# Kernel optimization log

Measured on AMD Instinct MI355X. Metric: run time of the kernel, lower is better.

Reference implementation:

```python
"""Hybrid autoregressive decoder trunk: DEPTH layers of
  x = x + 1/2 * SwiGLU_1(RMSNorm(x))                         (macaron half-step before mixing)
  u = RMSNorm(x); z = u @ W_in   (columns partitioned among pooling, GLA, SSM and the 3 branch gates)
  y_pool = causal multi-scale pooling mixer (4 channel groups, trailing windows 2/4/8/16)
  y_gla  = chunked gated linear attention (4 heads, low-rank forget gate, output gate)
  y_ssm  = S5-style complex-diagonal SSM (groups of 16 channels, 64 complex states each) + GLU
  x = x + (sum_b sigmoid(gate_b(u)) * (y_b @ W_br[b])) @ W_out
  x = x + 1/2 * SwiGLU_2(RMSNorm(x))                         (macaron half-step after mixing)
followed by one final RMSNorm.
Input x: (BATCH, SEQ, D_MODEL) float32; output: (BATCH, SEQ, D_MODEL).
"""
import jax
import jax.numpy as jnp
from jax import lax
import numpy as np

D_MODEL = 2048
BATCH = 4
SEQ = 4096
DEPTH = 2

D_FF = ((8 * D_MODEL // 3 + 255) // 256) * 256
EPS = 1e-6
POOL_WIDTH = D_MODEL // 4
POOL_WINDOWS = (2, 4, 8, 16)
POOL_GROUP = POOL_WIDTH // len(POOL_WINDOWS)
GLA_HEADS = 4
GLA_WIDTH = D_MODEL // 2
GLA_DK = GLA_WIDTH // 2 // GLA_HEADS
GLA_DV = GLA_WIDTH // GLA_HEADS
GLA_GATE_RANK = 16
GLA_TAU = 16.0
GLA_CHUNK = 64
SSM_WIDTH = D_MODEL // 4
SSM_GROUP = 16
SSM_GROUPS = SSM_WIDTH // SSM_GROUP
SSM_STATE = 64
DT_MIN = 1e-3
DT_MAX = 1e-1
N_BRANCH = 3
MIX_WIDTH = POOL_WIDTH + GLA_WIDTH + SSM_WIDTH
IN_SIZES = (POOL_WIDTH, GLA_HEADS * GLA_DK, GLA_HEADS * GLA_DK, GLA_WIDTH, GLA_WIDTH,
            GLA_GATE_RANK, SSM_WIDTH, N_BRANCH * D_MODEL)
IN_WIDTH = sum(IN_SIZES)


def rms_norm(x, g):
    xf = x.astype(jnp.float32)
    y = xf * lax.rsqrt(jnp.mean(xf * xf, axis=-1, keepdims=True) + EPS)
    return (y * g.astype(jnp.float32)).astype(x.dtype)


def swiglu(x, w_gate, w_up, w_down):
    return (jax.nn.silu(x @ w_gate) * (x @ w_up)) @ w_down


def split_columns(z):
    idx = np.cumsum(IN_SIZES)[:-1].tolist()
    return jnp.split(z, idx, axis=-1)


def pool_mixer(x, w_group, scale):
    """x: (B,S,POOL_WIDTH). Per group: trailing mean over window w (cumulative-sum form,
    count excludes positions before the sequence start) minus the token, then a per-group
    linear map and a per-channel scale."""
    B, S, _ = x.shape
    xf = x.astype(jnp.float32).reshape(B, S, len(POOL_WINDOWS), POOL_GROUP)
    csum = jnp.cumsum(xf, axis=1)
    pos = jnp.arange(1, S + 1, dtype=jnp.float32)
    means = []
    for i, w in enumerate(POOL_WINDOWS):
        c = csum[:, :, i]
        lagged = jnp.pad(c, ((0, 0), (w, 0), (0, 0)))[:, :S]
        means.append((c - lagged) / jnp.minimum(pos, float(w))[:, None])
    mean = jnp.stack(means, axis=2)
    mixed = jnp.einsum('bsgc,gcd->bsgd', mean - xf, w_group.astype(jnp.float32))
    return (mixed.reshape(B, S, POOL_WIDTH) * scale.astype(jnp.float32)).astype(x.dtype)


def gla_mixer(q, k, v, r, gate_lr, w_gate2, gate_bias, norm_gain):
    """Chunked gated linear attention. q,k: (B,S,H*dk); v,r: (B,S,H*dv); gate_lr: (B,S,rank).
    S_t = diag(alpha_t) S_{t-1} + k_t^T v_t, o_t = q_t S_t, alpha_t = sigmoid(.)^(1/tau)."""
    B, S, _ = q.shape
    H, C = GLA_HEADS, GLA_CHUNK
    N = S // C
    f32 = jnp.float32
    log_a = jax.nn.log_sigmoid((gate_lr @ w_gate2 + gate_bias).astype(f32)) / GLA_TAU

    def chunks(t, d):
        return t.reshape(B, N, C, H, d).transpose(0, 3, 1, 2, 4)

    qc = chunks(q.astype(f32), GLA_DK) * (GLA_DK ** -0.5)
    kc = chunks(k.astype(f32), GLA_DK)
    vc = chunks(v.astype(f32), GLA_DV)
    bc = jnp.cumsum(chunks(log_a, GLA_DK), axis=3)
    b_last = bc[:, :, :, C - 1:C, :]
    b_mid = bc[:, :, :, C // 2 - 1:C // 2, :]
    causal = jnp.tril(jnp.ones((C, C), dtype=bool))
    scores = jnp.einsum('bhnid,bhnjd->bhnij', qc * jnp.exp(bc - b_mid), kc * jnp.exp(b_mid - bc))
    scores = jnp.where(causal, scores, 0.0)
    o_intra = jnp.einsum('bhnij,bhnjv->bhniv', scores, vc)
    q_dec = qc * jnp.exp(bc)
    kv = jnp.einsum('bhncd,bhncv->nbhdv', kc * jnp.exp(b_last - bc), vc)
    chunk_decay = jnp.exp(b_last[:, :, :, 0, :]).transpose(2, 0, 1, 3)

    def step(state, inp):
        dec, kv_n = inp
        return dec[..., None] * state + kv_n, state

    _, states = lax.scan(step, jnp.zeros((B, H, GLA_DK, GLA_DV), f32), (chunk_decay, kv))
    o_inter = jnp.einsum('bhncd,nbhdv->bhncv', q_dec, states)
    o = (o_intra + o_inter).transpose(0, 2, 3, 1, 4).reshape(B, S, H, GLA_DV)
    o = o * lax.rsqrt(jnp.mean(o * o, axis=-1, keepdims=True) + EPS)
    o = o.reshape(B, S, GLA_WIDTH) * norm_gain.astype(f32)
    return (o * jax.nn.silu(r.astype(f32))).astype(q.dtype)


def s5_mixer(x, a_re, a_im, log_dt, b_re, b_im, c_re, c_im, d, w_glu):
    """x: (B,S,SSM_WIDTH). Each group of 16 channels drives one 64-dim complex-diagonal state
    (MIMO). ZOH: A_bar = exp(dt*A), B_bar = (A_bar - 1)/A * B. y = Re(C h) + D x, then GLU."""
    B, S, _ = x.shape
    f32 = jnp.float32
    a_re, a_im = a_re.astype(f32), a_im.astype(f32)
    b_re, b_im = b_re.astype(f32), b_im.astype(f32)
    xf = x.astype(f32)
    xg = xf.reshape(B, S, SSM_GROUPS, SSM_GROUP)
    dt = jnp.exp(log_dt.astype(f32))[:, None]
    mag = jnp.exp(dt * a_re)
    ab_re = mag * jnp.cos(dt * a_im)
    ab_im = mag * jnp.sin(dt * a_im)
    den = a_re * a_re + a_im * a_im
    f_re = ((ab_re - 1.0) * a_re + ab_im * a_im) / den
    f_im = (ab_im * a_re - (ab_re - 1.0) * a_im) / den
    bb_re = f_re[..., None] * b_re - f_im[..., None] * b_im
    bb_im = f_re[..., None] * b_im + f_im[..., None] * b_re
    u_re = jnp.einsum('bsgh,gph->bsgp', xg, bb_re)
    u_im = jnp.einsum('bsgh,gph->bsgp', xg, bb_im)

    def combine(e1, e2):
        a1r, a1i, h1r, h1i = e1
        a2r, a2i, h2r, h2i = e2
        return (a2r * a1r - a2i * a1i, a2r * a1i + a2i * a1r,
                a2r * h1r - a2i * h1i + h2r, a2r * h1i + a2i * h1r + h2i)

    def scan_one(ur, ui):
        ar = jnp.broadcast_to(ab_re, ur.shape)
        ai = jnp.broadcast_to(ab_im, ur.shape)
        _, _, hr, hi = lax.associative_scan(combine, (ar, ai, ur, ui), axis=0)
        return hr, hi

    h_re, h_im = jax.vmap(scan_one)(u_re, u_im)
    y = (jnp.einsum('bsgp,ghp->bsgh', h_re, c_re.astype(f32))
         - jnp.einsum('bsgp,ghp->bsgh', h_im, c_im.astype(f32)))
    y = y.reshape(B, S, SSM_WIDTH) + d.astype(f32) * xf
    y = jax.nn.gelu(y)
    y = y * jax.nn.sigmoid(y @ w_glu.astype(f32))
    return y.astype(x.dtype)


def _normal(key, shape, std):
    return jax.random.normal(key, shape, jnp.float32) * std


def setup_inputs(seed: int = 0) -> dict:
    key = jax.random.key(seed)
    k = jax.random.split(key, 32)
    L, D, F = DEPTH, D_MODEL, D_FF
    G, P, HG = SSM_GROUPS, SSM_STATE, SSM_GROUP
    nq = len(POOL_WINDOWS)
    a_im = jnp.pi * jnp.arange(P, dtype=jnp.float32)
    return {
        'x': _normal(k[0], (BATCH, SEQ, D), 1.0),
        'ffn1_norm': 1.0 + _normal(k[1], (L, D), 0.02),
        'ffn1_w_gate': _normal(k[2], (L, D, F), D ** -0.5),
        'ffn1_w_up': _normal(k[3], (L, D, F), D ** -0.5),
        'ffn1_w_down': _normal(k[4], (L, F, D), F ** -0.5),
        'mix_norm': 1.0 + _normal(k[5], (L, D), 0.02),
        'w_in': _normal(k[6], (L, D, IN_WIDTH), D ** -0.5),
        'pool_w': _normal(k[7], (L, nq, POOL_GROUP, POOL_GROUP), POOL_GROUP ** -0.5),
        'pool_scale': 1.0 + _normal(k[8], (L, POOL_WIDTH), 0.1),
        'gla_w_gate2': _normal(k[9], (L, GLA_GATE_RANK, GLA_HEADS * GLA_DK), GLA_GATE_RANK ** -0.5),
        'gla_gate_bias': _normal(k[10], (L, GLA_HEADS * GLA_DK), 0.01),
        'gla_norm': 1.0 + _normal(k[11], (L, GLA_WIDTH), 0.02),
        'ssm_a_re': -0.5 + _normal(k[12], (L, G, P), 0.01),
        'ssm_a_im': a_im + _normal(k[13], (L, G, P), 0.01),
        'ssm_log_dt': jax.random.uniform(k[14], (L, G), jnp.float32,
                                         float(np.log(DT_MIN)), float(np.log(DT_MAX))),
        'ssm_b_re': _normal(k[15], (L, G, P, HG), (2 * HG) ** -0.5),
        'ssm_b_im': _normal(k[16], (L, G, P, HG), (2 * HG) ** -0.5),
        'ssm_c_re': _normal(k[17], (L, G, HG, P), (2 * P) ** -0.5),
        'ssm_c_im': _normal(k[18], (L, G, HG, P), (2 * P) ** -0.5),
        'ssm_d': _normal(k[19], (L, SSM_WIDTH), 1.0),
        'ssm_w_glu': _normal(k[20], (L, SSM_WIDTH, SSM_WIDTH), SSM_WIDTH ** -0.5),
        'w_branch': _normal(k[21], (L, MIX_WIDTH, D), (MIX_WIDTH // 2) ** -0.5),
        'w_out': _normal(k[22], (L, D, D), D ** -0.5),
        'ffn2_norm': 1.0 + _normal(k[23], (L, D), 0.02),
        'ffn2_w_gate': _normal(k[24], (L, D, F), D ** -0.5),
        'ffn2_w_up': _normal(k[25], (L, D, F), D ** -0.5),
        'ffn2_w_down': _normal(k[26], (L, F, D), F ** -0.5),
        'final_norm': 1.0 + _normal(k[27], (D,), 0.02),
    }


def reference(x, ffn1_norm, ffn1_w_gate, ffn1_w_up, ffn1_w_down, mix_norm, w_in,
              pool_w, pool_scale, gla_w_gate2, gla_gate_bias, gla_norm,
              ssm_a_re, ssm_a_im, ssm_log_dt, ssm_b_re, ssm_b_im, ssm_c_re, ssm_c_im,
              ssm_d, ssm_w_glu, w_branch, w_out,
              ffn2_norm, ffn2_w_gate, ffn2_w_up, ffn2_w_down, final_norm):
    B, S, D = x.shape
    p0, p1 = POOL_WIDTH, POOL_WIDTH + GLA_WIDTH
    for l in range(DEPTH):
        x = x + 0.5 * swiglu(rms_norm(x, ffn1_norm[l]), ffn1_w_gate[l], ffn1_w_up[l], ffn1_w_down[l])
        u = rms_norm(x, mix_norm[l])
        z = u @ w_in[l]
        p_in, q, k, v, r, g_lr, s_in, gate_logits = split_columns(z)
        y_pool = pool_mixer(p_in, pool_w[l], pool_scale[l])
        y_gla = gla_mixer(q, k, v, r, g_lr, gla_w_gate2[l], gla_gate_bias[l], gla_norm[l])
        y_ssm = s5_mixer(s_in, ssm_a_re[l], ssm_a_im[l], ssm_log_dt[l], ssm_b_re[l], ssm_b_im[l],
                         ssm_c_re[l], ssm_c_im[l], ssm_d[l], ssm_w_glu[l])
        gates = jax.nn.sigmoid(gate_logits.astype(jnp.float32)).astype(x.dtype).reshape(B, S, N_BRANCH, D)
        wb = w_branch[l]
        merged = (gates[:, :, 0] * (y_pool @ wb[:p0])
                  + gates[:, :, 1] * (y_gla @ wb[p0:p1])
                  + gates[:, :, 2] * (y_ssm @ wb[p1:]))
        x = x + merged @ w_out[l]
        x = x + 0.5 * swiglu(rms_norm(x, ffn2_norm[l]), ffn2_w_gate[l], ffn2_w_up[l], ffn2_w_down[l])
    return rms_norm(x, final_norm)
```

## Files before the change

### kernel.hip

```cpp
#include <hip/hip_runtime.h>
#include <hip/hip_cooperative_groups.h>
#include <cstdio>
#include <cstdint>
namespace cg = cooperative_groups;

#ifndef MK_MULTI_LAUNCH
#define MK_MULTI_LAUNCH 0
#endif

#define LAS __attribute__((address_space(3)))
typedef unsigned short bf16_t;
typedef short bf16x8 __attribute__((ext_vector_type(8)));
typedef float f32x4 __attribute__((ext_vector_type(4)));
typedef unsigned u32x4 __attribute__((ext_vector_type(4)));
typedef unsigned u32x2 __attribute__((ext_vector_type(2)));

constexpr int T = 16384, DM = 2048, FF = 5632, SEQ = 4096;
constexpr int ZW = 10240;
constexpr int ZC_POOL = 0, ZC_Q = 512, ZC_K = 1024, ZC_V = 1536, ZC_R = 2560, ZC_S = 3584, ZC_G = 4096;
constexpr int YC_GLA = 512, YC_SSM = 1536;
constexpr int INW = 10256;
constexpr float EPS = 1e-6f;

constexpr size_t MiB = 1u << 20;
constexpr size_t WS_RSS = 0;
constexpr size_t WS_BAR = 917504;
constexpr size_t WS_WGT = 1 * MiB;
constexpr size_t WS_L64 = 1 * MiB + 131072;
constexpr size_t WS_GLR = 2 * MiB;
constexpr size_t WS_DEC = 3 * MiB;
constexpr size_t WS_KT = 4 * MiB;
constexpr size_t WS_E = 5 * MiB;
constexpr size_t WS_HC = 9 * MiB;
constexpr size_t WS_MET = 11 * MiB;
constexpr size_t WS_MCT = 19 * MiB;
constexpr size_t WS_YS = 27 * MiB;
constexpr size_t WS_W1U = 43 * MiB, WS_W1D = 87 * MiB, WS_WIN = 109 * MiB, WS_WBR = 149 * MiB, WS_WO = 157 * MiB, WS_WGLU = 165 * MiB;
constexpr size_t WS_W2U = 166 * MiB, WS_W2D = 210 * MiB;
constexpr size_t WS_XB = 232 * MiB, WS_Y = 296 * MiB, WS_MB = 360 * MiB, WS_KV = 424 * MiB, WS_Z = 488 * MiB, WS_END = 808 * MiB;

constexpr int LDS_BYTES = 147456;

__device__ __forceinline__ unsigned f2bf(float f) { unsigned u = __float_as_uint(f); return (u + 0x7fffu + ((u >> 16) & 1u)) >> 16; }
__device__ __forceinline__ float bf2f(unsigned short b) { return __uint_as_float(((unsigned)b) << 16); }
__device__ __forceinline__ unsigned pk2(float lo, float hi) { return f2bf(lo) | (f2bf(hi) << 16); }
__device__ __forceinline__ float bflo(unsigned w) { return __uint_as_float(w << 16); }
__device__ __forceinline__ float bfhi(unsigned w) { return __uint_as_float(w & 0xffff0000u); }
__device__ __forceinline__ float wave_sum(float v) {
#pragma unroll
    for (int o = 1; o < 64; o <<= 1) v += __shfl_xor(v, o);
    return v;
}
__device__ __forceinline__ float sigmoid_f(float x) { return __builtin_amdgcn_rcpf(1.f + __expf(-x)); }
__device__ __forceinline__ float gelu_tanh_f(float x) {
    const float u = 0.7978845608028654f * (x + 0.044715f * x * x * x);
    const float t = 1.f - 2.f * __builtin_amdgcn_rcpf(1.f + __expf(2.f * u));
    return 0.5f * x * (1.f + t);
}
#define LDS_WAIT() asm volatile("s_waitcnt lgkmcnt(0)" ::: "memory")
__device__ __forceinline__ int otid() { int t = threadIdx.x; asm volatile("" : "+v"(t)); return t; }
__device__ __forceinline__ f32x4 mfma16(bf16x8 a, bf16x8 b, f32x4 c) { return __builtin_amdgcn_mfma_f32_16x16x32_bf16(a, b, c, 0, 0, 0); }

namespace pg8 {
constexpr int BM = 256, BK = 64, HALF = 128, HTB = HALF * BK * 2, STAGE_BYTES = 8 * HTB, NXCD = 8, WGM = 8;
__host__ __device__ __forceinline__ int lds_byte(int r, int c) { const int st = (r >> 4) * 2 + (c >> 5), rr = r & 15, cc = c & 31, ob = rr * 64 + cc * 2; return st * 1024 + (ob ^ (((ob >> 9) & 1) << 5)); }
__host__ __device__ __forceinline__ void stage_rc(int b, int& R, int& C) { const int st = b / 1024, sb = b % 1024, swz = sb ^ (((sb >> 9) & 1) << 5); R = (st >> 1) * 16 + swz / 64; C = (st & 1) * 32 + (swz % 64) / 2; }
__host__ __device__ __forceinline__ int perm32(int rho) { const int n = rho >> 4, i = rho & 15; return 8 * (i >> 2) + 4 * n + (i & 3); }

struct Unit { int pm, pn; };
struct Gemm { const bf16_t* A; const bf16_t* Bt; int M, N, K, lda, ldb; };

struct StaticOrder {
    int nM, nN, nwg, G, c;
    __device__ void init(int M, int N, int G_, int c_) { nM = M / BM; nN = N / BM; nwg = nM * nN; G = G_; c = c_; }
    __device__ bool next(int i, Unit& u) const {
        const long L = (long)i * G + c; if (L >= nwg) return false;
        int wgid = (int)L; { const int q = nwg / NXCD, r = nwg % NXCD, xcd = wgid % NXCD, off = wgid / NXCD; wgid = (xcd < r ? xcd * (q + 1) : r * (q + 1) + (xcd - r) * q) + off; }
        const int nig = WGM * nN, gid = wgid / nig, fm = gid * WGM, gsz = (nM - fm) < WGM ? (nM - fm) : WGM;
        u.pm = fm + ((wgid % nig) % gsz); u.pn = (wgid % nig) / gsz; return true;
    }
};

template <class Epi>
__device__ __forceinline__ void gemm_phase(LAS unsigned char* lds, const Gemm g, const StaticOrder& S, const Epi& E) {
    const int tid = otid(), wid = __builtin_amdgcn_readfirstlane(tid >> 6), lane = tid & 63, wr = wid >> 2, wc = wid & 3, fr = lane & 15, fq = lane >> 4;
    const int nt = g.K / BK;
    unsigned voffA[2], voffB[2];
#pragma unroll
    for (int i = 0; i < 2; ++i) { int R, C; stage_rc(tid * 16 + i * 8192, R, C); const int Rb = (R & ~31) + perm32(R & 31);
        voffA[i] = (unsigned)(R * g.lda + C) * 2u; voffB[i] = (unsigned)(Rb * g.ldb + C) * 2u; }
    const size_t kstep = (size_t)(BK * 2);
    const size_t hstepA = (size_t)HALF * g.lda * 2, hstepB = (size_t)HALF * g.ldb * 2;
    const size_t tstepA = 2 * hstepA, tstepB = 2 * hstepB;
    const unsigned ldsw = (unsigned)wid * 1024u;
    const int aoff = lds_byte(wr * 64 + fr, fq * 8), boff = lds_byte(wc * 32 + fr, fq * 8);
#define PG8_SA(b, h) (((b) * 2 + (h)) * HTB)
#define PG8_SB(b, h) ((4 + (b) * 2 + (h)) * HTB)
#define PG8_STAGE(bufoff, gbase, voff) do { _Pragma("unroll") for (int _i = 0; _i < 2; ++_i) \
        __builtin_amdgcn_global_load_lds((const unsigned*)((const char*)(gbase) + (voff)[_i]), (LAS unsigned*)(lds + (bufoff) + ldsw + _i * 8192), 16, 0, 0); } while (0)
#define PG8_LDA(dst, b, h) do { _Pragma("unroll") for (int m = 0; m < 4; ++m) _Pragma("unroll") for (int k = 0; k < 2; ++k) dst[m][k] = *(const LAS bf16x8*)(lds + PG8_SA(b, h) + aoff + m * 2048 + k * 1024); } while (0)
#define PG8_LDB(dst, b, h) do { _Pragma("unroll") for (int n = 0; n < 2; ++n) _Pragma("unroll") for (int k = 0; k < 2; ++k) dst[n][k] = *(const LAS bf16x8*)(lds + PG8_SB(b, h) + boff + n * 2048 + k * 1024); } while (0)
#define PG8_MMA(ai, bj, At, Bt) do { __builtin_amdgcn_s_setprio(1); _Pragma("unroll") for (int m = 0; m < 4; ++m) _Pragma("unroll") for (int n = 0; n < 2; ++n) _Pragma("unroll") for (int k = 0; k < 2; ++k) \
        acc[ai][bj][m][n] = __builtin_amdgcn_mfma_f32_16x16x32_bf16(Bt[n][k], At[m][k], acc[ai][bj][m][n], 0, 0, 0); __builtin_amdgcn_s_setprio(0); } while (0)
#define PG8_WAIT_V(n) asm volatile("s_waitcnt vmcnt(" #n ")" ::: "memory")
#define PG8_WAIT_L(n) asm volatile("s_waitcnt lgkmcnt(" #n ")" ::: "memory")
#define PG8_BAR __builtin_amdgcn_s_barrier()
#define PG8_SCHED __builtin_amdgcn_sched_barrier(0)
    Unit cur, nxt; int ui = 0;
    if (!S.next(0, cur)) return;
    f32x4 acc[2][2][4][2];
#pragma unroll
    for (int a = 0; a < 2; ++a)
#pragma unroll
        for (int b = 0; b < 2; ++b)
#pragma unroll
            for (int m = 0; m < 4; ++m)
#pragma unroll
                for (int n = 0; n < 2; ++n) acc[a][b][m][n] = (f32x4){0.f, 0.f, 0.f, 0.f};
    bf16x8 At[4][2], B0[2][2], B1[2][2];
    const char* cA = (const char*)g.A + (size_t)cur.pm * tstepA; const char* cB = (const char*)g.Bt + (size_t)cur.pn * tstepB;
    PG8_STAGE(PG8_SB(0, 0), cB, voffB); PG8_STAGE(PG8_SB(0, 1), cB + hstepB, voffB); PG8_STAGE(PG8_SA(0, 0), cA, voffA); PG8_STAGE(PG8_SA(0, 1), cA + hstepA, voffA);
    if (wr == 1) PG8_BAR;
    PG8_WAIT_V(2); PG8_BAR;
    PG8_STAGE(PG8_SB(1, 0), cB + kstep, voffB); PG8_STAGE(PG8_SA(1, 0), cA + kstep, voffA); PG8_STAGE(PG8_SB(1, 1), cB + hstepB + kstep, voffB);
    PG8_WAIT_V(6); PG8_BAR;
    for (;;) {
        const bool has_next = S.next(ui + 1, nxt);
        const char* nA = has_next ? (const char*)g.A + (size_t)nxt.pm * tstepA : cA; const char* nB = has_next ? (const char*)g.Bt + (size_t)nxt.pn * tstepB : cB;
        for (int t = 0; t < nt; t += 2) {
            const bool last = (t == nt - 2);
            const char* a1 = cA + (size_t)(t + 1) * kstep;
            const char* a2 = last ? nA : cA + (size_t)(t + 2) * kstep; const char* b2 = last ? nB : cB + (size_t)(t + 2) * kstep;
            const char* a3 = a2 + kstep; const char* b3 = b2 + kstep;
            PG8_LDB(B0, 0, 0); PG8_LDB(B1, 0, 1); PG8_SCHED; PG8_LDA(At, 0, 0); PG8_STAGE(PG8_SA(1, 1), a1 + hstepA, voffA);
            PG8_WAIT_V(8); PG8_WAIT_L(0); PG8_BAR; PG8_MMA(0, 0, At, B0); PG8_MMA(0, 1, At, B1); PG8_BAR; PG8_SCHED;
            PG8_LDA(At, 0, 1); PG8_STAGE(PG8_SB(0, 0), b2, voffB); PG8_STAGE(PG8_SB(0, 1), b2 + hstepB, voffB); PG8_STAGE(PG8_SA(0, 0), a2, voffA);
            PG8_WAIT_V(8); PG8_WAIT_L(0); PG8_BAR; PG8_MMA(1, 0, At, B0); PG8_MMA(1, 1, At, B1); PG8_BAR; PG8_SCHED;
            PG8_LDB(B0, 1, 0); PG8_LDB(B1, 1, 1); PG8_SCHED; PG8_LDA(At, 1, 0); PG8_STAGE(PG8_SA(0, 1), a2 + hstepA, voffA);
            PG8_WAIT_V(8); PG8_WAIT_L(0); PG8_BAR; PG8_MMA(0, 0, At, B0); PG8_MMA(0, 1, At, B1); PG8_BAR; PG8_SCHED;
            PG8_LDA(At, 1, 1); PG8_STAGE(PG8_SB(1, 0), b3, voffB); PG8_STAGE(PG8_SB(1, 1), b3 + hstepB, voffB); PG8_STAGE(PG8_SA(1, 0), a3, voffA);
            PG8_WAIT_V(8); PG8_WAIT_L(0); PG8_BAR; PG8_MMA(1, 0, At, B0); PG8_MMA(1, 1, At, B1); PG8_BAR; PG8_SCHED;
        }
        if (wr == 0) PG8_BAR;
        E(acc, cur, wr, wc, fr, fq);
        if (!has_next) break;
#pragma unroll
        for (int a = 0; a < 2; ++a)
#pragma unroll
            for (int b = 0; b < 2; ++b)
#pragma unroll
                for (int m = 0; m < 4; ++m)
#pragma unroll
                    for (int n = 0; n < 2; ++n) acc[a][b][m][n] = (f32x4){0.f, 0.f, 0.f, 0.f};
        cur = nxt; cA = nA; cB = nB; ++ui;
        if (wr == 1) PG8_BAR;
    }
    PG8_WAIT_V(0);
    PG8_BAR;
#undef PG8_SA
#undef PG8_SB
#undef PG8_STAGE
#undef PG8_LDA
#undef PG8_LDB
#undef PG8_MMA
#undef PG8_WAIT_V
#undef PG8_WAIT_L
#undef PG8_BAR
#undef PG8_SCHED
}

typedef const f32x4 (&AccRef)[2][2][4][2];

struct EpiFfnUp {
    bf16_t* H; const unsigned long long* rss;
    __device__ __forceinline__ void operator()(AccRef acc, const Unit& u, int wr, int wc, int fr, int fq) const {
        const int row0 = u.pm * BM + wr * 64 + fr, col0 = u.pn * 128 + wc * 32 + 8 * fq;
#pragma unroll
        for (int ai = 0; ai < 2; ++ai)
#pragma unroll
            for (int m = 0; m < 4; ++m) {
                const int row = row0 + ai * HALF + m * 16;
                const float rinv = rsqrtf((float)rss[row] * (1.f / (16777216.f * DM)) + EPS);
                float h[8];
#pragma unroll
                for (int n = 0; n < 2; ++n)
#pragma unroll
                    for (int j = 0; j < 4; ++j) { const float gg = acc[ai][0][m][n][j] * rinv, uu = acc[ai][1][m][n][j] * rinv; h[n * 4 + j] = gg * uu * sigmoid_f(gg); }
// ... 22 lines not shown
                        for (int j = 0; j < 4; ++j) { const float v = acc[ai][bj][m][n][j] * rinv; h[n * 4 + j] = sg ? sigmoid_f(v) : v; }
                    u32x4 o; o.x = pk2(h[0], h[1]); o.y = pk2(h[2], h[3]); o.z = pk2(h[4], h[5]); o.w = pk2(h[6], h[7]);
                    *(u32x4*)(Z + (size_t)row * ZW + col0 + bj * HALF) = o;
                }
            }
    }
};
struct EpiResid {
    const float* xin; float* xout; bf16_t* XB; unsigned long long* rssn; float scale;
    __device__ __forceinline__ void operator()(AccRef acc, const Unit& u, int wr, int wc, int fr, int fq) const {
        const int row0 = u.pm * BM + wr * 64 + fr, col0 = u.pn * BM + wc * 32 + 8 * fq;
#pragma unroll
        for (int ai = 0; ai < 2; ++ai)
#pragma unroll
            for (int m = 0; m < 4; ++m) {
                const int row = row0 + ai * HALF + m * 16;
                float ss = 0.f;
#pragma unroll
                for (int bj = 0; bj < 2; ++bj) {
                    const size_t off = (size_t)row * DM + col0 + bj * HALF;
                    f32x4 x0 = *(const f32x4*)(xin + off), x1 = *(const f32x4*)(xin + off + 4);
                    x0 = x0 + acc[ai][bj][m][0] * scale; x1 = x1 + acc[ai][bj][m][1] * scale;
                    *(f32x4*)(xout + off) = x0; *(f32x4*)(xout + off + 4) = x1;
                    u32x4 o; o.x = pk2(x0[0], x0[1]); o.y = pk2(x0[2], x0[3]); o.z = pk2(x1[0], x1[1]); o.w = pk2(x1[2], x1[3]);
                    *(u32x4*)(XB + off) = o;
                    ss += x0[0] * x0[0] + x0[1] * x0[1] + x0[2] * x0[2] + x0[3] * x0[3] + x1[0] * x1[0] + x1[1] * x1[1] + x1[2] * x1[2] + x1[3] * x1[3];
                }
                ss += __shfl_xor(ss, 16); ss += __shfl_xor(ss, 32);
                if (fq == 0) atomicAdd(rssn + row, (unsigned long long)(ss * 16777216.f));
            }
    }
};
struct EpiBranch {
    const bf16_t* G; bf16_t* MB; int accum;
    __device__ __forceinline__ void operator()(AccRef acc, const Unit& u, int wr, int wc, int fr, int fq) const {
        const int row0 = u.pm * BM + wr * 64 + fr, col0 = u.pn * BM + wc * 32 + 8 * fq;
#pragma unroll
        for (int ai = 0; ai < 2; ++ai)
#pragma unroll
            for (int m = 0; m < 4; ++m) {
                const int row = row0 + ai * HALF + m * 16;
#pragma unroll
                for (int bj = 0; bj < 2; ++bj) {
                    const int col = col0 + bj * HALF;
                    const u32x4 gv = *(const u32x4*)(G + (size_t)row * ZW + col);
                    u32x4 pv = (u32x4){0u, 0u, 0u, 0u};
                    if (accum) pv = *(const u32x4*)(MB + (size_t)row * DM + col);
                    const f32x4 a0 = acc[ai][bj][m][0], a1 = acc[ai][bj][m][1];
                    u32x4 o;
                    o.x = pk2(bflo(pv.x) + bflo(gv.x) * a0[0], bfhi(pv.x) + bfhi(gv.x) * a0[1]);
                    o.y = pk2(bflo(pv.y) + bflo(gv.y) * a0[2], bfhi(pv.y) + bfhi(gv.y) * a0[3]);
                    o.z = pk2(bflo(pv.z) + bflo(gv.z) * a1[0], bfhi(pv.z) + bfhi(gv.z) * a1[1]);
                    o.w = pk2(bflo(pv.w) + bflo(gv.w) * a1[2], bfhi(pv.w) + bfhi(gv.w) * a1[3]);
                    *(u32x4*)(MB + (size_t)row * DM + col) = o;
                }
            }
    }
};
struct EpiGlu {
    const bf16_t* YS; bf16_t* Y;
    __device__ __forceinline__ void operator()(AccRef acc, const Unit& u, int wr, int wc, int fr, int fq) const {
        const int row0 = u.pm * BM + wr * 64 + fr, col0 = u.pn * BM + wc * 32 + 8 * fq;
#pragma unroll
        for (int ai = 0; ai < 2; ++ai)
#pragma unroll
            for (int m = 0; m < 4; ++m) {
                const int row = row0 + ai * HALF + m * 16;
#pragma unroll
                for (int bj = 0; bj < 2; ++bj) {
// ... 61 lines not shown
    pr = e * cs; pi = e * sn;
}

__device__ __forceinline__ void phase_prep(const Args& a, int l, unsigned char* lds, int G) {
    const int tid = otid(), lane = tid & 63, wave = tid >> 6;
    unsigned char* ws = a.ws;
    const int gw = blockIdx.x * 8 + wave, NGW = G * 8;
    unsigned* scr = (unsigned*)(lds + wave * 16384);
    const float* f1n = a.in[I_F1N] + (size_t)l * DM; const float* f2n = a.in[I_F2N] + (size_t)l * DM; const float* mxn = a.in[I_MIXN] + (size_t)l * DM;
    const float* f1g = a.in[I_F1G] + (size_t)l * DM * FF; const float* f1u = a.in[I_F1U] + (size_t)l * DM * FF; const float* f1d = a.in[I_F1D] + (size_t)l * FF * DM;
    const float* f2g = a.in[I_F2G] + (size_t)l * DM * FF; const float* f2u = a.in[I_F2U] + (size_t)l * DM * FF; const float* f2d = a.in[I_F2D] + (size_t)l * FF * DM;
    const float* win = a.in[I_WIN] + (size_t)l * DM * INW; const float* wbr = a.in[I_WBR] + (size_t)l * DM * DM; const float* wout = a.in[I_WOUT] + (size_t)l * DM * DM;
    const float* wglu = a.in[I_WGLU] + (size_t)l * 512 * 512;
    constexpr int IT_FU = (DM / 64) * (FF / 64), IT_FD = (FF / 64) * (DM / 64), IT_WA = (DM / 64) * (3584 / 64), IT_WB = (DM / 64) * (6656 / 64),
                  IT_BR = (1536 / 64) * (DM / 64), IT_WO = (DM / 64) * (DM / 64), IT_GL = (512 / 64) * (512 / 64);
    constexpr int IT_TOTAL = 4 * IT_FU + 2 * IT_FD + IT_WA + IT_WB + IT_BR + IT_WO + IT_GL;
    for (int it = gw; it < IT_TOTAL; it += NGW) {
        int r = it;
        if (tr_try(r, f1g, FF, DM, FF, 0, f1n, (bf16_t*)(ws + WS_W1U), DM, 0, 1, scr, lane)) continue;
        if (tr_try(r, f1u, FF, DM, FF, 0, f1n, (bf16_t*)(ws + WS_W1U), DM, 128, 1, scr, lane)) continue;
        if (tr_try(r, f2g, FF, DM, FF, 0, f2n, (bf16_t*)(ws + WS_W2U), DM, 0, 1, scr, lane)) continue;
        if (tr_try(r, f2u, FF, DM, FF, 0, f2n, (bf16_t*)(ws + WS_W2U), DM, 128, 1, scr, lane)) continue;
        if (tr_try(r, f1d, DM, FF, DM, 0, nullptr, (bf16_t*)(ws + WS_W1D), FF, 0, 0, scr, lane)) continue;
        if (tr_try(r, f2d, DM, FF, DM, 0, nullptr, (bf16_t*)(ws + WS_W2D), FF, 0, 0, scr, lane)) continue;
        if (tr_try(r, win, INW, DM, 3584, 0, mxn, (bf16_t*)(ws + WS_WIN), DM, 0, 0, scr, lane)) continue;
        if (tr_try(r, win, INW, DM, 6656, 3600, mxn, (bf16_t*)(ws + WS_WIN), DM, 3584, 0, scr, lane)) continue;
        if (tr_try(r, wbr + (size_t)512 * DM, DM, 1536, DM, 0, nullptr, (bf16_t*)(ws + WS_WBR) + 512, DM, 0, 0, scr, lane)) continue;
        if (tr_try(r, wout, DM, DM, DM, 0, nullptr, (bf16_t*)(ws + WS_WO), DM, 0, 0, scr, lane)) continue;
        tr_try(r, wglu, 512, 512, 512, 0, nullptr, (bf16_t*)(ws + WS_WGLU), 512, 0, 0, scr, lane);
    }
    {
        const float* pw = a.in[I_POOLW] + (size_t)l * 4 * 128 * 128; const float* ps = a.in[I_POOLS] + (size_t)l * 512;
        bf16_t* WbT = (bf16_t*)(ws + WS_WBR);
        for (int n = blockIdx.x; n < DM; n += G) {
            const int k = tid, g = k >> 7;
            const float* pr = pw + (size_t)k * 128;
            float s = 0.f;
#pragma unroll 8
            for (int d = 0; d < 128; ++d) s += pr[d] * ps[g * 128 + d] * wbr[(size_t)(g * 128 + d) * DM + n];
            WbT[(size_t)n * DM + k] = (bf16_t)f2bf(s);
        }
    }
    {
        bf16_t* WGT = (bf16_t*)(ws + WS_WGT);
        for (int i = blockIdx.x * 512 + tid; i < 16 * DM; i += G * 512) { const int j = i >> 11, k = i & 2047; WGT[i] = (bf16_t)f2bf(mxn[k] * win[(size_t)k * INW + 3584 + j]); }
    }
    {
        const float* are = a.in[I_ARE] + (size_t)l * 32 * 64; const float* aim = a.in[I_AIM] + (size_t)l * 32 * 64; const float* ldt = a.in[I_LDT] + (size_t)l * 32;
        const float* bre = a.in[I_BRE] + (size_t)l * 32 * 64 * 16; const float* bim = a.in[I_BIM] + (size_t)l * 32 * 64 * 16;
        const float* cre = a.in[I_CRE] + (size_t)l * 32 * 16 * 64; const float* cim = a.in[I_CIM] + (size_t)l * 32 * 16 * 64;
        const float* sd = a.in[I_SD] + (size_t)l * 512;
        bf16_t* KT = (bf16_t*)(ws + WS_KT); bf16_t* MET = (bf16_t*)(ws + WS_MET); bf16_t* MCT = (bf16_t*)(ws + WS_MCT); float* L64 = (float*)(ws + WS_L64);
        float* s_pw = (float*)lds;
        float* s_f = s_pw + 128;
        float* s_bbr = s_f + 128;
        float* s_bbi = s_bbr + 1024;
        __syncthreads();
        for (int it = blockIdx.x; it < 32 * 65; it += G) {
            const int g = it / 65, j = it % 65;
            if (tid < 64) {
                const int p = tid;
                const double dt = (double)expf(ldt[g]);
                const double ar = (double)are[g * 64 + p], ai = (double)aim[g * 64 + p];
                double pr, pi, l1r, l1i;
                cpow_d(dt * ai, dt * ar, j, pr, pi);
                cpow_d(dt * ai, dt * ar, 1, l1r, l1i);
                const double den = ar * ar + ai * ai;
                const double fr = ((l1r - 1.0) * ar + l1i * ai) / den, fi = (l1i * ar - (l1r - 1.0) * ai) / den;
                s_pw[2 * p] = (float)pr; s_pw[2 * p + 1] = (float)pi; s_f[2 * p] = (float)fr; s_f[2 * p + 1] = (float)fi;
                if (j == 64) { L64[(g * 64 + p) * 2] = (float)pr; L64[(g * 64 + p) * 2 + 1] = (float)pi; }
            }
            __syncthreads();
#pragma unroll
            for (int i = 0; i < 2; ++i) { const int idx = tid + i * 512, p = idx >> 4; const float fr = s_f[2 * p], fi = s_f[2 * p + 1];
                const float br = bre[(size_t)g * 1024 + idx], bi = bim[(size_t)g * 1024 + idx];
                s_bbr[idx] = fr * br - fi * bi; s_bbi[idx] = fr * bi + fi * br; }
            __syncthreads();
            if (j < 64) {
                if (tid < 256) {
                    const int h = tid >> 4, hp = tid & 15; float s = 0.f;
                    for (int p = 0; p < 64; ++p) { const float cr = cre[(size_t)(g * 16 + h) * 64 + p], ci = cim[(size_t)(g * 16 + h) * 64 + p], pr = s_pw[2 * p], pi = s_pw[2 * p + 1];
                        const float wr = cr * pr - ci * pi, wi = cr * pi + ci * pr; s += wr * s_bbr[p * 16 + hp] - wi * s_bbi[p * 16 + hp]; }
                    if (j == 0 && h == hp) s += sd[g * 16 + h];
                    KT[((size_t)(g * 64 + j) * 16 + h) * 16 + hp] = (bf16_t)f2bf(s);
                }
#pragma unroll
                for (int i = 0; i < 2; ++i) { const int idx = tid + i * 512, p = idx >> 4, hp = idx & 15; const float pr = s_pw[2 * p], pi = s_pw[2 * p + 1], br = s_bbr[idx], bi = s_bbi[idx];
                    const int jp = 63 - j;
                    MET[((size_t)(g * 128 + p) * 64 + jp) * 16 + hp] = (bf16_t)f2bf(pr * br - pi * bi);
                    MET[((size_t)(g * 128 + 64 + p) * 64 + jp) * 16 + hp] = (bf16_t)f2bf(pr * bi + pi * br); }
            }
            if (j >= 1) {
                const int sp = j - 1;
#pragma unroll
                for (int i = 0; i < 2; ++i) { const int idx = tid + i * 512, h = idx >> 6, p = idx & 63; const float cr = cre[(size_t)(g * 16 + h) * 64 + p], ci = cim[(size_t)(g * 16 + h) * 64 + p], pr = s_pw[2 * p], pi = s_pw[2 * p + 1];
                    const size_t base = ((size_t)g * 1024 + sp * 16 + h) * 128;
                    MCT[base + p] = (bf16_t)f2bf(cr * pr - ci * pi); MCT[base + 64 + p] = (bf16_t)f2bf(-(cr * pi + ci * pr)); }
            }
            __syncthreads();
        }
    }
    if (l == 0) {
        const float* x = a.in[I_X]; bf16_t* XB = (bf16_t*)(ws + WS_XB); unsigned long long* rss = (unsigned long long*)(ws + WS_RSS);
        for (int row = gw; row < T; row += NGW) {
            const f32x4* xr = (const f32x4*)(x + (size_t)row * DM) + lane; u32x2* o = (u32x2*)(XB + (size_t)row * DM) + lane;
            float ss = 0.f;
#pragma unroll
            for (int i = 0; i < 8; ++i) { const f32x4 v = xr[64 * i]; ss += v[0] * v[0] + v[1] * v[1] + v[2] * v[2] + v[3] * v[3]; u32x2 w; w.x = pk2(v[0], v[1]); w.y = pk2(v[2], v[3]); o[64 * i] = w; }
            ss = wave_sum(ss);
            if (lane == 0) rss[row] = (unsigned long long)(ss * 16777216.f);
        }
        for (int i = blockIdx.x * 512 + tid; i < 6 * T; i += G * 512) rss[T + i] = 0ull;
    }
}

__device__ __forceinline__ void phase_glr(const Args& a, const unsigned long long* rss, int G) {
    const int tid = otid(), lane = tid & 63, wave = tid >> 6, r16 = lane & 15, quad = lane >> 4;
    const int gw = blockIdx.x * 8 + wave, NGW = G * 8;
    const bf16_t* XB = (const bf16_t*)(a.ws + WS_XB); const bf16_t* WGT = (const bf16_t*)(a.ws + WS_WGT); float* GLR = (float*)(a.ws + WS_GLR);
    for (int task = gw; task < T / 16; task += NGW) {
        const int r0 = task * 16;
        f32x4 acc = (f32x4){0.f, 0.f, 0.f, 0.f};
        const bf16_t* ap = XB + (size_t)(r0 + r16) * DM + quad * 8; const bf16_t* bp = WGT + (size_t)r16 * DM + quad * 8;
#pragma unroll 8
        for (int kb = 0; kb < 64; ++kb) acc = mfma16(*(const bf16x8*)(ap + kb * 32), *(const bf16x8*)(bp + kb * 32), acc);
#pragma unroll
        for (int i = 0; i < 4; ++i) { const int row = r0 + quad * 4 + i; GLR[(size_t)row * 16 + r16] = acc[i] * rsqrtf((float)rss[row] * (1.f / (16777216.f * DM)) + EPS); }
    }
}
// ... 436 lines not shown
            phase_glr(a, rssb + (size_t)(3 * l + 1) * T, G);
#endif
        } else if (k == 4) {
#ifndef NO_GLA
            for (int u = blockIdx.x; u < 1024; u += G) gla_kv_unit(a, l, lds, u);
#endif
#ifndef NO_SSM
            for (int u = G - 1 - (int)blockIdx.x; u < 128; u += G) ssm_end_unit(a, u);
#endif
#ifndef NO_POOL
            phase_pool(a, G);
#endif
        } else if (k == 5) {
#ifndef NO_GLA
            gla_scan(a, G);
#endif
#ifndef NO_SSM
            { const int id = (G - 1 - (int)blockIdx.x) * 512 + otid(); if (id < 8192) ssm_scan(a, id); }
#endif
        } else if (k == 6) {
#ifndef NO_GLA
            for (int u = blockIdx.x; u < 1024; u += G) gla_out_unit(a, l, lds, u);
#endif
#ifndef NO_SSM
            for (int u = blockIdx.x; u < 512; u += G) ssm_out_unit(a, u);
#endif
        } else if (k == 7) {
            pg8::Gemm g{(const bf16_t*)(ws + WS_YS), (const bf16_t*)(ws + WS_WGLU), T, 512, 512, 512, 512};
            pg8::StaticOrder S; S.init(T, 512, G, (int)blockIdx.x);
            pg8::EpiGlu E{(const bf16_t*)(ws + WS_YS), (bf16_t*)(ws + WS_Y)};
            pg8::gemm_phase(ldsl, g, S, E);
        } else if (k == 8) {
            const bf16_t* Y = (const bf16_t*)(ws + WS_Y); const bf16_t* Wb = (const bf16_t*)(ws + WS_WBR); const bf16_t* Zg = (const bf16_t*)(ws + WS_Z) + ZC_G;
            pg8::StaticOrder S; S.init(T, DM, G, (int)blockIdx.x);
            { pg8::Gemm g{Y, Wb, T, DM, 512, DM, DM}; pg8::EpiBranch E{Zg, (bf16_t*)(ws + WS_MB), 0}; pg8::gemm_phase(ldsl, g, S, E); }
            { pg8::Gemm g{Y + 512, Wb + 512, T, DM, 1024, DM, DM}; pg8::EpiBranch E{Zg + 2048, (bf16_t*)(ws + WS_MB), 1}; pg8::gemm_phase(ldsl, g, S, E); }
            { pg8::Gemm g{Y + 1536, Wb + 1536, T, DM, 512, DM, DM}; pg8::EpiBranch E{Zg + 4096, (bf16_t*)(ws + WS_MB), 1}; pg8::gemm_phase(ldsl, g, S, E); }
        } else if (k == 9) {
            pg8::Gemm g{(const bf16_t*)(ws + WS_MB), (const bf16_t*)(ws + WS_WO), T, DM, DM, DM, DM};
            pg8::StaticOrder S; S.init(T, DM, G, (int)blockIdx.x);
            pg8::EpiResid E{a.out, a.out, (bf16_t*)(ws + WS_XB), rssb + (size_t)(3 * l + 2) * T, 1.0f};
            pg8::gemm_phase(ldsl, g, S, E);
        }
#ifdef PROBE_K
        }
#endif
    }
}

extern "C" void kernel_launch(void* const* d_in, const int* in_sizes, int n_in, void* d_out, int out_size, void* d_ws, size_t ws_size, hipStream_t stream) {
    static int grid = 0;
    if (grid == 0) {
        if (n_in != 28 || in_sizes[0] != T * DM || out_size != T * DM || ws_size < WS_END) {
            fprintf(stderr, "kernel_launch: unexpected problem (n_in %d, in0 %d, out %d, ws %zu, need %zu)\n", n_in, n_in > 0 ? in_sizes[0] : -1, out_size, ws_size, (size_t)WS_END);
            grid = -1; return;
        }
        int dev = 0, cus = 0, per_cu = 0;
        hipGetDevice(&dev);
        hipDeviceGetAttribute(&cus, hipDeviceAttributeMultiprocessorCount, dev);
        hipFuncSetAttribute((const void*)mega_fwd, hipFuncAttributeMaxDynamicSharedMemorySize, LDS_BYTES);
        hipOccupancyMaxActiveBlocksPerMultiprocessor(&per_cu, (const void*)mega_fwd, 512, LDS_BYTES);
        if (per_cu < 1) per_cu = 1;
        if (per_cu > 1) per_cu = 1;
        grid = 256;
        if (cus * per_cu < 256) { fprintf(stderr, "kernel_launch: needs 256 co-resident workgroups (have %d x %d)\n", cus, per_cu); grid = -1; return; }
        (void)hipGetLastError();
    }
    if (grid < 0) return;
    Args a{};
    for (int i = 0; i < 28; ++i) a.in[i] = (const float*)d_in[i];
// ... 15 lines not shown
```

Baseline: 7.266 ms.

## Merge branch GEMMs into one segmented schedule and parallelize weight prep

The three per-branch GEMMs now run as one gemm_phase with a segmented tile order, so each output tile's three K-segments run back to back in a single pipelined loop instead of three separate phases. The pooled-weight fold now computes eight output columns per block with vector loads. The SSM kernel precompute handles eight powers per iteration using all threads, with C staged in LDS. bf16 packing switches to a hardware convert. Together these cut phase drain/refill, idle threads and scalar global reads in setup work. The risk is extra LDS use and reliance on the blockIdx*8 coverage assumption for the weight fold.

```diff
diff --git a/kernel.hip b/kernel.hip
--- a/kernel.hip
+++ b/kernel.hip
@@ -41,9 +41,11 @@
 
 constexpr int LDS_BYTES = 147456;
 
-__device__ __forceinline__ unsigned f2bf(float f) { unsigned u = __float_as_uint(f); return (u + 0x7fffu + ((u >> 16) & 1u)) >> 16; }
+typedef __bf16 bf16v2_t __attribute__((ext_vector_type(2)));
+typedef float f32v2_t __attribute__((ext_vector_type(2)));
+__device__ __forceinline__ unsigned pk2(float lo, float hi) { const f32v2_t v = {lo, hi}; const bf16v2_t b = __builtin_convertvector(v, bf16v2_t); return __builtin_bit_cast(unsigned, b); }
+__device__ __forceinline__ unsigned f2bf(float f) { return pk2(f, 0.f) & 0xffffu; }
 __device__ __forceinline__ float bf2f(unsigned short b) { return __uint_as_float(((unsigned)b) << 16); }
-__device__ __forceinline__ unsigned pk2(float lo, float hi) { return f2bf(lo) | (f2bf(hi) << 16); }
 __device__ __forceinline__ float bflo(unsigned w) { return __uint_as_float(w << 16); }
 __device__ __forceinline__ float bfhi(unsigned w) { return __uint_as_float(w & 0xffff0000u); }
 __device__ __forceinline__ float wave_sum(float v) {
@@ -67,24 +69,32 @@
 __host__ __device__ __forceinline__ void stage_rc(int b, int& R, int& C) { const int st = b / 1024, sb = b % 1024, swz = sb ^ (((sb >> 9) & 1) << 5); R = (st >> 1) * 16 + swz / 64; C = (st & 1) * 32 + (swz % 64) / 2; }
 __host__ __device__ __forceinline__ int perm32(int rho) { const int n = rho >> 4, i = rho & 15; return 8 * (i >> 2) + 4 * n + (i & 3); }
 
-struct Unit { int pm, pn; };
+struct Unit { int pm, pn, seg; };
 struct Gemm { const bf16_t* A; const bf16_t* Bt; int M, N, K, lda, ldb; };
 
 struct StaticOrder {
+    static constexpr bool SEGMENTED = false;
     int nM, nN, nwg, G, c;
+    __device__ __forceinline__ int koff(const Unit&) const { return 0; }
+    __device__ __forceinline__ int nt(const Unit&) const { return 0; }
     __device__ void init(int M, int N, int G_, int c_) { nM = M / BM; nN = N / BM; nwg = nM * nN; G = G_; c = c_; }
     __device__ bool next(int i, Unit& u) const {
         const long L = (long)i * G + c; if (L >= nwg) return false;
         int wgid = (int)L; { const int q = nwg / NXCD, r = nwg % NXCD, xcd = wgid % NXCD, off = wgid / NXCD; wgid = (xcd < r ? xcd * (q + 1) : r * (q + 1) + (xcd - r) * q) + off; }
         const int nig = WGM * nN, gid = wgid / nig, fm = gid * WGM, gsz = (nM - fm) < WGM ? (nM - fm) : WGM;
-        u.pm = fm + ((wgid % nig) % gsz); u.pn = (wgid % nig) / gsz; return true;
+        u.pm = fm + ((wgid % nig) % gsz); u.pn = (wgid % nig) / gsz; u.seg = 0; return true;
     }
 };
-
-template <class Epi>
-__device__ __forceinline__ void gemm_phase(LAS unsigned char* lds, const Gemm g, const StaticOrder& S, const Epi& E) {
+struct BranchOrder : StaticOrder {
+    static constexpr bool SEGMENTED = true;
+    __device__ bool next(int i, Unit& u) const { const bool ok = StaticOrder::next(i / 3, u); u.seg = i % 3; return ok; }
+    __device__ __forceinline__ int koff(const Unit& u) const { return u.seg == 0 ? 0 : (u.seg == 1 ? 512 : 1536); }
+    __device__ __forceinline__ int nt(const Unit& u) const { return u.seg == 1 ? 16 : 8; }
+};
+
+template <class Epi, class Sched>
+__device__ __forceinline__ void gemm_phase(LAS unsigned char* lds, const Gemm g, const Sched& S, const Epi& E) {
     const int tid = otid(), wid = __builtin_amdgcn_readfirstlane(tid >> 6), lane = tid & 63, wr = wid >> 2, wc = wid & 3, fr = lane & 15, fq = lane >> 4;
-    const int nt = g.K / BK;
     unsigned voffA[2], voffB[2];
 #pragma unroll
     for (int i = 0; i < 2; ++i) { int R, C; stage_rc(tid * 16 + i * 8192, R, C); const int Rb = (R & ~31) + perm32(R & 31);
@@ -118,7 +128,8 @@
 #pragma unroll
                 for (int n = 0; n < 2; ++n) acc[a][b][m][n] = (f32x4){0.f, 0.f, 0.f, 0.f};
     bf16x8 At[4][2], B0[2][2], B1[2][2];
-    const char* cA = (const char*)g.A + (size_t)cur.pm * tstepA; const char* cB = (const char*)g.Bt + (size_t)cur.pn * tstepB;
+    int nt = Sched::SEGMENTED ? S.nt(cur) : g.K / BK;
+    const char* cA = (const char*)g.A + (size_t)cur.pm * tstepA + (size_t)S.koff(cur) * 2; const char* cB = (const char*)g.Bt + (size_t)cur.pn * tstepB + (size_t)S.koff(cur) * 2;
     PG8_STAGE(PG8_SB(0, 0), cB, voffB); PG8_STAGE(PG8_SB(0, 1), cB + hstepB, voffB); PG8_STAGE(PG8_SA(0, 0), cA, voffA); PG8_STAGE(PG8_SA(0, 1), cA + hstepA, voffA);
     if (wr == 1) PG8_BAR;
     PG8_WAIT_V(2); PG8_BAR;
@@ -126,7 +137,7 @@
     PG8_WAIT_V(6); PG8_BAR;
     for (;;) {
         const bool has_next = S.next(ui + 1, nxt);
-        const char* nA = has_next ? (const char*)g.A + (size_t)nxt.pm * tstepA : cA; const char* nB = has_next ? (const char*)g.Bt + (size_t)nxt.pn * tstepB : cB;
+        const char* nA = has_next ? (const char*)g.A + (size_t)nxt.pm * tstepA + (size_t)S.koff(nxt) * 2 : cA; const char* nB = has_next ? (const char*)g.Bt + (size_t)nxt.pn * tstepB + (size_t)S.koff(nxt) * 2 : cB;
         for (int t = 0; t < nt; t += 2) {
             const bool last = (t == nt - 2);
             const char* a1 = cA + (size_t)(t + 1) * kstep;
@@ -153,6 +164,7 @@
 #pragma unroll
                     for (int n = 0; n < 2; ++n) acc[a][b][m][n] = (f32x4){0.f, 0.f, 0.f, 0.f};
         cur = nxt; cA = nA; cB = nB; ++ui;
+        if (Sched::SEGMENTED) nt = S.nt(cur);
         if (wr == 1) PG8_BAR;
     }
     PG8_WAIT_V(0);
@@ -241,9 +253,10 @@
     }
 };
 struct EpiBranch {
-    const bf16_t* G; bf16_t* MB; int accum;
+    const bf16_t* G0; bf16_t* MB;
     __device__ __forceinline__ void operator()(AccRef acc, const Unit& u, int wr, int wc, int fr, int fq) const {
         const int row0 = u.pm * BM + wr * 64 + fr, col0 = u.pn * BM + wc * 32 + 8 * fq;
+        const bf16_t* G = G0 + u.seg * 2048; const bool accum = u.seg > 0;
 #pragma unroll
         for (int ai = 0; ai < 2; ++ai)
 #pragma unroll
@@ -371,14 +384,19 @@
     {
         const float* pw = a.in[I_POOLW] + (size_t)l * 4 * 128 * 128; const float* ps = a.in[I_POOLS] + (size_t)l * 512;
         bf16_t* WbT = (bf16_t*)(ws + WS_WBR);
-        for (int n = blockIdx.x; n < DM; n += G) {
-            const int k = tid, g = k >> 7;
-            const float* pr = pw + (size_t)k * 128;
-            float s = 0.f;
-#pragma unroll 8
-            for (int d = 0; d < 128; ++d) s += pr[d] * ps[g * 128 + d] * wbr[(size_t)(g * 128 + d) * DM + n];
-            WbT[(size_t)n * DM + k] = (bf16_t)f2bf(s);
-        }
+        const int n0 = blockIdx.x * 8, k = tid, g = k >> 7;
+        const float* pr = pw + (size_t)k * 128;
+        float s[8];
+#pragma unroll
+        for (int i = 0; i < 8; ++i) s[i] = 0.f;
+#pragma unroll 4
+        for (int d = 0; d < 128; ++d) {
+            const float pv = pr[d] * ps[g * 128 + d];
+            const f32x4 w0 = *(const f32x4*)(wbr + (size_t)(g * 128 + d) * DM + n0), w1 = *(const f32x4*)(wbr + (size_t)(g * 128 + d) * DM + n0 + 4);
+            s[0] += pv * w0[0]; s[1] += pv * w0[1]; s[2] += pv * w0[2]; s[3] += pv * w0[3]; s[4] += pv * w1[0]; s[5] += pv * w1[1]; s[6] += pv * w1[2]; s[7] += pv * w1[3];
+        }
+#pragma unroll
+        for (int i = 0; i < 8; ++i) WbT[(size_t)(n0 + i) * DM + k] = (bf16_t)f2bf(s[i]);
     }
     {
         bf16_t* WGT = (bf16_t*)(ws + WS_WGT);
@@ -390,24 +408,28 @@
         const float* cre = a.in[I_CRE] + (size_t)l * 32 * 16 * 64; const float* cim = a.in[I_CIM] + (size_t)l * 32 * 16 * 64;
         const float* sd = a.in[I_SD] + (size_t)l * 512;
         bf16_t* KT = (bf16_t*)(ws + WS_KT); bf16_t* MET = (bf16_t*)(ws + WS_MET); bf16_t* MCT = (bf16_t*)(ws + WS_MCT); float* L64 = (float*)(ws + WS_L64);
-        float* s_pw = (float*)lds;
-        float* s_f = s_pw + 128;
-        float* s_bbr = s_f + 128;
+        float* s_cr = (float*)lds;
+        float* s_ci = s_cr + 1024;
+        float* s_bbr = s_ci + 1024;
         float* s_bbi = s_bbr + 1024;
+        float* s_pw = s_bbi + 1024;
+        float* s_f = s_pw + 1024;
         __syncthreads();
-        for (int it = blockIdx.x; it < 32 * 65; it += G) {
-            const int g = it / 65, j = it % 65;
-            if (tid < 64) {
-                const int p = tid;
+        for (int it = blockIdx.x; it < 32 * 9; it += G) {
+            const int g = it / 9, jb = it % 9;
+            {
+                const int p = tid & 63, jj = tid >> 6, j = jb * 8 + jj;
                 const double dt = (double)expf(ldt[g]);
                 const double ar = (double)are[g * 64 + p], ai = (double)aim[g * 64 + p];
-                double pr, pi, l1r, l1i;
-                cpow_d(dt * ai, dt * ar, j, pr, pi);
-                cpow_d(dt * ai, dt * ar, 1, l1r, l1i);
-                const double den = ar * ar + ai * ai;
-                const double fr = ((l1r - 1.0) * ar + l1i * ai) / den, fi = (l1i * ar - (l1r - 1.0) * ai) / den;
-                s_pw[2 * p] = (float)pr; s_pw[2 * p + 1] = (float)pi; s_f[2 * p] = (float)fr; s_f[2 * p + 1] = (float)fi;
-                if (j == 64) { L64[(g * 64 + p) * 2] = (float)pr; L64[(g * 64 + p) * 2 + 1] = (float)pi; }
+                if (j <= 64) { double pr, pi; cpow_d(dt * ai, dt * ar, j, pr, pi); s_pw[(jj * 64 + p) * 2] = (float)pr; s_pw[(jj * 64 + p) * 2 + 1] = (float)pi;
+                    if (j == 64) { L64[(g * 64 + p) * 2] = (float)pr; L64[(g * 64 + p) * 2 + 1] = (float)pi; } }
+                if (tid < 64) {
+                    double l1r, l1i; cpow_d(dt * ai, dt * ar, 1, l1r, l1i);
+                    const double den = ar * ar + ai * ai;
+                    s_f[2 * p] = (float)(((l1r - 1.0) * ar + l1i * ai) / den); s_f[2 * p + 1] = (float)((l1i * ar - (l1r - 1.0) * ai) / den);
+                }
+#pragma unroll
+                for (int i = 0; i < 2; ++i) { const int idx = tid + i * 512; s_cr[idx] = cre[(size_t)g * 1024 + idx]; s_ci[idx] = cim[(size_t)g * 1024 + idx]; }
             }
             __syncthreads();
 #pragma unroll
@@ -415,25 +437,27 @@
                 const float br = bre[(size_t)g * 1024 + idx], bi = bim[(size_t)g * 1024 + idx];
                 s_bbr[idx] = fr * br - fi * bi; s_bbi[idx] = fr * bi + fi * br; }
             __syncthreads();
-            if (j < 64) {
-                if (tid < 256) {
-                    const int h = tid >> 4, hp = tid & 15; float s = 0.f;
-                    for (int p = 0; p < 64; ++p) { const float cr = cre[(size_t)(g * 16 + h) * 64 + p], ci = cim[(size_t)(g * 16 + h) * 64 + p], pr = s_pw[2 * p], pi = s_pw[2 * p + 1];
-                        const float wr = cr * pr - ci * pi, wi = cr * pi + ci * pr; s += wr * s_bbr[p * 16 + hp] - wi * s_bbi[p * 16 + hp]; }
-                    if (j == 0 && h == hp) s += sd[g * 16 + h];
-                    KT[((size_t)(g * 64 + j) * 16 + h) * 16 + hp] = (bf16_t)f2bf(s);
+#pragma unroll 1
+            for (int i = 0; i < 4; ++i) {
+                const int o = tid + i * 512, jj = o >> 8, h = (o >> 4) & 15, hp = o & 15, j = jb * 8 + jj;
+                if (j < 64) {
+                    float sacc = 0.f;
+#pragma unroll 8
+                    for (int p = 0; p < 64; ++p) { const float cr = s_cr[h * 64 + p], ci = s_ci[h * 64 + p], pr = s_pw[(jj * 64 + p) * 2], pi = s_pw[(jj * 64 + p) * 2 + 1];
+                        sacc += (cr * pr - ci * pi) * s_bbr[p * 16 + hp] - (cr * pi + ci * pr) * s_bbi[p * 16 + hp]; }
+                    if (j == 0 && h == hp) sacc += sd[g * 16 + h];
+                    KT[((size_t)(g * 64 + j) * 16 + h) * 16 + hp] = (bf16_t)f2bf(sacc);
                 }
-#pragma unroll
-                for (int i = 0; i < 2; ++i) { const int idx = tid + i * 512, p = idx >> 4, hp = idx & 15; const float pr = s_pw[2 * p], pi = s_pw[2 * p + 1], br = s_bbr[idx], bi = s_bbi[idx];
+            }
+#pragma unroll 4
+            for (int i = 0; i < 16; ++i) {
+                const int o = tid + i * 512, jj = o >> 10, j = jb * 8 + jj;
+                if (j < 64) { const int p = (o >> 4) & 63, hp = o & 15; const float pr = s_pw[(jj * 64 + p) * 2], pi = s_pw[(jj * 64 + p) * 2 + 1], br = s_bbr[p * 16 + hp], bi = s_bbi[p * 16 + hp];
                     const int jp = 63 - j;
                     MET[((size_t)(g * 128 + p) * 64 + jp) * 16 + hp] = (bf16_t)f2bf(pr * br - pi * bi);
                     MET[((size_t)(g * 128 + 64 + p) * 64 + jp) * 16 + hp] = (bf16_t)f2bf(pr * bi + pi * br); }
-            }
-            if (j >= 1) {
-                const int sp = j - 1;
-#pragma unroll
-                for (int i = 0; i < 2; ++i) { const int idx = tid + i * 512, h = idx >> 6, p = idx & 63; const float cr = cre[(size_t)(g * 16 + h) * 64 + p], ci = cim[(size_t)(g * 16 + h) * 64 + p], pr = s_pw[2 * p], pi = s_pw[2 * p + 1];
-                    const size_t base = ((size_t)g * 1024 + sp * 16 + h) * 128;
+                if (j >= 1 && j <= 64) { const int h = (o >> 6) & 15, p = o & 63; const float cr = s_cr[h * 64 + p], ci = s_ci[h * 64 + p], pr = s_pw[(jj * 64 + p) * 2], pi = s_pw[(jj * 64 + p) * 2 + 1];
+                    const size_t base = ((size_t)g * 1024 + (j - 1) * 16 + h) * 128;
                     MCT[base + p] = (bf16_t)f2bf(cr * pr - ci * pi); MCT[base + 64 + p] = (bf16_t)f2bf(-(cr * pi + ci * pr)); }
             }
             __syncthreads();
@@ -936,10 +960,9 @@
             pg8::gemm_phase(ldsl, g, S, E);
         } else if (k == 8) {
             const bf16_t* Y = (const bf16_t*)(ws + WS_Y); const bf16_t* Wb = (const bf16_t*)(ws + WS_WBR); const bf16_t* Zg = (const bf16_t*)(ws + WS_Z) + ZC_G;
-            pg8::StaticOrder S; S.init(T, DM, G, (int)blockIdx.x);
-            { pg8::Gemm g{Y, Wb, T, DM, 512, DM, DM}; pg8::EpiBranch E{Zg, (bf16_t*)(ws + WS_MB), 0}; pg8::gemm_phase(ldsl, g, S, E); }
-            { pg8::Gemm g{Y + 512, Wb + 512, T, DM, 1024, DM, DM}; pg8::EpiBranch E{Zg + 2048, (bf16_t*)(ws + WS_MB), 1}; pg8::gemm_phase(ldsl, g, S, E); }
-            { pg8::Gemm g{Y + 1536, Wb + 1536, T, DM, 512, DM, DM}; pg8::EpiBranch E{Zg + 4096, (bf16_t*)(ws + WS_MB), 1}; pg8::gemm_phase(ldsl, g, S, E); }
+            pg8::BranchOrder S; S.init(T, DM, G, (int)blockIdx.x);
+            pg8::Gemm g{Y, Wb, T, DM, DM, DM, DM}; pg8::EpiBranch E{Zg, (bf16_t*)(ws + WS_MB)};
+            pg8::gemm_phase(ldsl, g, S, E);
         } else if (k == 9) {
             pg8::Gemm g{(const bf16_t*)(ws + WS_MB), (const bf16_t*)(ws + WS_WO), T, DM, DM, DM, DM};
             pg8::StaticOrder S; S.init(T, DM, G, (int)blockIdx.x);
```

New measurement: 7.040 ms. -3.1%, faster.
